# Kernel tuning notes

Hardware: AMD Instinct MI355X
Metric: run time of the kernel (lower is better)

## Reference

```python
"""Hybrid YOCO-style decoder trunk: RG-LRU layers (self-decoder) followed by forgetting-attention layers (cross-decoder).

Inputs:  x (BATCH, SEQ, D_MODEL) float32 residual stream, mem (BATCH, 256, D_MODEL) float32 memory tokens, plus weights.
Output:  (BATCH, SEQ, D_MODEL).
Layers 0..N_A-1 (mixer A): RMSNorm -> one combined projection [lru-x | lru-gate | mem-query] -> causal conv4 + RG-LRU (gelu gated)
  in parallel with 4-head memory cross-attention -> concat -> one output projection -> residual; RMSNorm -> PEER -> residual.
After the last A layer (including its PEER): one shared K / V / forget-gate projection of the stream (QK-normed keys,
  cumulative log forget gates), reused by every B layer.
Layers N_A..DEPTH-1 (mixer B): RMSNorm -> one combined projection [fox-query | mem-query] -> causal forgetting attention
  against the shared K/V in 128-query blocks, in parallel with memory cross-attention -> concat -> one output projection
  -> residual; RMSNorm -> PEER -> residual.
"""
import jax, jax.numpy as jnp
from jax import lax

D_MODEL = 2048
BATCH = 4
SEQ = 4096
DEPTH = 2

HEAD_DIM = 128
MIX_WIDTH = D_MODEL
MEM_WIDTH = D_MODEL // 4
N_MEM_HEADS = MEM_WIDTH // HEAD_DIM
N_MEM = 256
LRU_WIDTH = MIX_WIDTH - MEM_WIDTH
N_LRU_BLOCKS = LRU_WIDTH // HEAD_DIM
FOX_WIDTH = MIX_WIDTH - MEM_WIDTH
N_FOX_HEADS = FOX_WIDTH // HEAD_DIM
CONV_WIDTH = 4
LRU_C = 8.0
BLOCK_Q = 128
PEER_HEADS = 8
N_KEYS = 128
N_EXPERTS = N_KEYS * N_KEYS
PEER_TOPK = 16
D_QUERY = 256
PEER_HALF = D_QUERY // 2
PEER_CHUNK = 128
N_A_LAYERS = (DEPTH + 1) // 2
N_B_LAYERS = DEPTH // 2
RMS_EPS = 1e-6


def rmsnorm(x, g):
    xf = x.astype(jnp.float32)
    y = xf * lax.rsqrt(jnp.mean(xf * xf, axis=-1, keepdims=True) + RMS_EPS)
    return (y * g.astype(jnp.float32)).astype(x.dtype)


def causal_conv(x, w, b):
    c = x.shape[-1]
    y = lax.conv_general_dilated(x, w[:, None, :], window_strides=(1,), padding=((CONV_WIDTH - 1, 0),),
                                 dimension_numbers=('NWC', 'WIO', 'NWC'), feature_group_count=c)
    return y + b


def rg_lru(x, gate_w, gate_b, lam):
    b_, s_, c_ = x.shape
    xb = x.reshape(b_, s_, N_LRU_BLOCKS, HEAD_DIM)
    gates = (jnp.einsum('bsnc,ncg->bsng', xb, gate_w) + gate_b).astype(jnp.float32)
    r = jax.nn.sigmoid(gates[..., :HEAD_DIM]).reshape(b_, s_, c_)
    i = jax.nn.sigmoid(gates[..., HEAD_DIM:]).reshape(b_, s_, c_)
    log_a = -LRU_C * r * jax.nn.softplus(-lam.astype(jnp.float32))
    a = jnp.exp(log_a)
    u = jnp.sqrt(-jnp.expm1(2.0 * log_a)) * (i * x.astype(jnp.float32))

    def combine(left, right):
        a1, b1 = left
        a2, b2 = right
        return a1 * a2, a2 * b1 + b2

    _, h = lax.associative_scan(combine, (a, u), axis=1)
    return h.astype(x.dtype)


def mem_attention(qm, mem_n, w_kv, q_g, k_g):
    b_, s_, _ = qm.shape
    kv = mem_n @ w_kv
    k = rmsnorm(kv[..., :MEM_WIDTH].reshape(b_, N_MEM, N_MEM_HEADS, HEAD_DIM), k_g)
    v = kv[..., MEM_WIDTH:].reshape(b_, N_MEM, N_MEM_HEADS, HEAD_DIM)
    q = rmsnorm(qm.reshape(b_, s_, N_MEM_HEADS, HEAD_DIM), q_g)
    s = jnp.einsum('bshd,bmhd->bhsm', q, k).astype(jnp.float32) * (HEAD_DIM ** -0.5)
    p = jax.nn.softmax(s, axis=-1)
    o = jnp.einsum('bhsm,bmhd->bshd', p.astype(v.dtype), v)
    return o.reshape(b_, s_, MEM_WIDTH)


def shared_kv(x, norm_g, w_kvf, b_f, k_g):
    b_, s_, _ = x.shape
    z = rmsnorm(x, norm_g) @ w_kvf
    k = rmsnorm(z[..., :FOX_WIDTH].reshape(b_, s_, N_FOX_HEADS, HEAD_DIM), k_g)
    v = z[..., FOX_WIDTH:2 * FOX_WIDTH].reshape(b_, s_, N_FOX_HEADS, HEAD_DIM)
    log_f = jax.nn.log_sigmoid((z[..., 2 * FOX_WIDTH:] + b_f).astype(jnp.float32))
    c = jnp.cumsum(log_f, axis=1).transpose(0, 2, 1)
    return k, v, c


def forgetting_attention(q, k, v, c):
    b_, s_, h_, d_ = q.shape
    n_blocks = s_ // BLOCK_Q
    qb = q.reshape(b_, n_blocks, BLOCK_Q, h_, d_).transpose(1, 0, 2, 3, 4)
    cb = c.reshape(b_, h_, n_blocks, BLOCK_Q).transpose(2, 0, 1, 3)
    key_pos = jnp.arange(s_)

    def one_block(args):
        qi, ci, blk = args
        s = jnp.einsum('bqhd,bkhd->bhqk', qi, k).astype(jnp.float32) * (HEAD_DIM ** -0.5)
        s = s + ci[..., :, None] - c[:, :, None, :]
        q_pos = blk * BLOCK_Q + jnp.arange(BLOCK_Q)
        mask = key_pos[None, :] <= q_pos[:, None]
        s = jnp.where(mask, s, -jnp.inf)
        p = jax.nn.softmax(s, axis=-1)
        return jnp.einsum('bhqk,bkhd->bqhd', p.astype(v.dtype), v)

    out = lax.map(one_block, (qb, cb, jnp.arange(n_blocks)))
    return out.transpose(1, 0, 2, 3, 4).reshape(b_, s_, h_ * d_)


def peer(h, w_q, subkeys, u, v):
    b_, s_, d_ = h.shape
    t_ = b_ * s_
    hf = h.reshape(t_, d_)
    q = (hf @ w_q).reshape(t_, PEER_HEADS, 2, PEER_HALF)
    scores = jnp.einsum('thpc,hpkc->thpk', q, subkeys).astype(jnp.float32)
    top_s, top_i = lax.top_k(scores, PEER_TOPK)
    cand_s = top_s[:, :, 0, :, None] + top_s[:, :, 1, None, :]
    cand_i = top_i[:, :, 0, :, None] * N_KEYS + top_i[:, :, 1, None, :]
    best_s, best_j = lax.top_k(cand_s.reshape(t_, PEER_HEADS, PEER_TOPK * PEER_TOPK), PEER_TOPK)
    idx = jnp.take_along_axis(cand_i.reshape(t_, PEER_HEADS, PEER_TOPK * PEER_TOPK), best_j, axis=-1)
    g = jax.nn.softmax(best_s, axis=-1).astype(h.dtype)
    n_sel = PEER_HEADS * PEER_TOPK
    n_chunks = t_ // PEER_CHUNK

    def one_chunk(args):
        xc, ic, gc = args
        act = jax.nn.gelu(jnp.einsum('ced,cd->ce', u[ic], xc))
        return jnp.einsum('ce,ced->cd', gc * act, v[ic])

    out = lax.map(one_chunk, (hf.reshape(n_chunks, PEER_CHUNK, d_),
                              idx.reshape(n_chunks, PEER_CHUNK, n_sel),
                              g.reshape(n_chunks, PEER_CHUNK, n_sel)))
    return out.reshape(b_, s_, d_)


def setup_inputs(seed: int = 0) -> dict:
    key = jax.random.key(seed)
    ks = jax.random.split(key, 32)
    f32 = jnp.float32
    nrm = lambda k, shape, scale: jax.random.normal(k, shape, f32) * scale
    gain = lambda k, shape: 1.0 + 0.02 * jax.random.normal(k, shape, f32)
    a0 = jax.random.uniform(ks[8], (N_A_LAYERS, LRU_WIDTH), f32, 0.9, 0.999) ** (1.0 / LRU_C)
    return {
        "x": nrm(ks[0], (BATCH, SEQ, D_MODEL), 1.0),
        "mem": nrm(ks[1], (BATCH, N_MEM, D_MODEL), 1.0),
        "a_norm_g": gain(ks[2], (N_A_LAYERS, D_MODEL)),
        "a_w_in": nrm(ks[3], (N_A_LAYERS, D_MODEL, 2 * LRU_WIDTH + MEM_WIDTH), D_MODEL ** -0.5),
        "a_conv_w": nrm(ks[4], (N_A_LAYERS, CONV_WIDTH, LRU_WIDTH), CONV_WIDTH ** -0.5),
        "a_conv_b": nrm(ks[5], (N_A_LAYERS, LRU_WIDTH), 0.02),
        "a_gate_w": nrm(ks[6], (N_A_LAYERS, N_LRU_BLOCKS, HEAD_DIM, 2 * HEAD_DIM), HEAD_DIM ** -0.5),
        "a_gate_b": nrm(ks[7], (N_A_LAYERS, N_LRU_BLOCKS, 2 * HEAD_DIM), 0.02),
        "a_lambda": jnp.log(a0) - jnp.log1p(-a0),
        "a_w_out": nrm(ks[9], (N_A_LAYERS, MIX_WIDTH, D_MODEL), MIX_WIDTH ** -0.5),
        "s_norm_g": gain(ks[10], (D_MODEL,)),
        "s_w_kvf": nrm(ks[11], (D_MODEL, 2 * FOX_WIDTH + N_FOX_HEADS), D_MODEL ** -0.5),
        "s_b_f": 2.0 + 0.5 * jax.random.normal(ks[12], (N_FOX_HEADS,), f32),
        "s_k_norm_g": gain(ks[13], (HEAD_DIM,)),
        "b_norm_g": gain(ks[14], (N_B_LAYERS, D_MODEL)),
        "b_w_in": nrm(ks[15], (N_B_LAYERS, D_MODEL, FOX_WIDTH + MEM_WIDTH), D_MODEL ** -0.5),
        "b_q_norm_g": gain(ks[16], (N_B_LAYERS, HEAD_DIM)),
        "b_w_out": nrm(ks[17], (N_B_LAYERS, MIX_WIDTH, D_MODEL), MIX_WIDTH ** -0.5),
        "m_norm_g": gain(ks[18], (DEPTH, D_MODEL)),
        "m_w_kv": nrm(ks[19], (DEPTH, D_MODEL, 2 * MEM_WIDTH), D_MODEL ** -0.5),
        "m_q_norm_g": gain(ks[20], (DEPTH, HEAD_DIM)),
        "m_k_norm_g": gain(ks[21], (DEPTH, HEAD_DIM)),
        "p_norm_g": gain(ks[22], (DEPTH, D_MODEL)),
        "p_w_q": nrm(ks[23], (DEPTH, D_MODEL, PEER_HEADS * D_QUERY), D_MODEL ** -0.5),
        "p_subkeys": nrm(ks[24], (DEPTH, PEER_HEADS, 2, N_KEYS, PEER_HALF), PEER_HALF ** -0.5),
        "p_u": nrm(ks[25], (DEPTH, N_EXPERTS, D_MODEL), D_MODEL ** -0.5),
        "p_v": nrm(ks[26], (DEPTH, N_EXPERTS, D_MODEL), (PEER_HEADS * PEER_TOPK) ** -0.5),
    }


def reference(x, mem, a_norm_g, a_w_in, a_conv_w, a_conv_b, a_gate_w, a_gate_b, a_lambda, a_w_out,
              s_norm_g, s_w_kvf, s_b_f, s_k_norm_g, b_norm_g, b_w_in, b_q_norm_g, b_w_out,
              m_norm_g, m_w_kv, m_q_norm_g, m_k_norm_g, p_norm_g, p_w_q, p_subkeys, p_u, p_v):
    b_, s_, _ = x.shape
    k_sh = v_sh = c_sh = None
    for layer in range(DEPTH):
        mem_n = rmsnorm(mem, m_norm_g[layer])
        if layer < N_A_LAYERS:
            i = layer
            z = rmsnorm(x, a_norm_g[i]) @ a_w_in[i]
            xb = causal_conv(z[..., :LRU_WIDTH], a_conv_w[i], a_conv_b[i])
            yb = z[..., LRU_WIDTH:2 * LRU_WIDTH]
            qm = z[..., 2 * LRU_WIDTH:]
            main = rg_lru(xb, a_gate_w[i], a_gate_b[i], a_lambda[i]) * jax.nn.gelu(yb)
            w_out = a_w_out[i]
        else:
            if layer == N_A_LAYERS:
                k_sh, v_sh, c_sh = shared_kv(x, s_norm_g, s_w_kvf, s_b_f, s_k_norm_g)
            j = layer - N_A_LAYERS
            z = rmsnorm(x, b_norm_g[j]) @ b_w_in[j]
            q = rmsnorm(z[..., :FOX_WIDTH].reshape(b_, s_, N_FOX_HEADS, HEAD_DIM), b_q_norm_g[j])
            qm = z[..., FOX_WIDTH:]
            main = forgetting_attention(q, k_sh, v_sh, c_sh)
            w_out = b_w_out[j]
        mo = mem_attention(qm, mem_n, m_w_kv[layer], m_q_norm_g[layer], m_k_norm_g[layer])
        x = x + jnp.concatenate([main, mo], axis=-1) @ w_out
        x = x + peer(rmsnorm(x, p_norm_g[layer]), p_w_q[layer], p_subkeys[layer], p_u[layer], p_v[layer])
    return x
```

## Files before the change

kernel.hip:

```cpp
#include <hip/hip_runtime.h>
#include <hip/hip_cooperative_groups.h>
#include <cstdio>
#include <cstdint>
namespace cg = cooperative_groups;

#define LAS __attribute__((address_space(3)))
#define GAS __attribute__((address_space(1)))
typedef unsigned short bf16_t;
typedef short bf16x8 __attribute__((ext_vector_type(8)));
typedef short s16x4 __attribute__((ext_vector_type(4)));
typedef float f32x4 __attribute__((ext_vector_type(4)));
typedef float f32x2 __attribute__((ext_vector_type(2)));
typedef float f32x16 __attribute__((ext_vector_type(16)));
typedef unsigned u32x4 __attribute__((ext_vector_type(4)));
typedef unsigned u32x2 __attribute__((ext_vector_type(2)));
typedef _Float16 h2 __attribute__((ext_vector_type(2)));

constexpr int NB = 4, SEQ = 4096, T = NB * SEQ, DM = 2048, LRU = 1536, MEMW = 512, NMEM = 256, NH = 12, HD = 128;
constexpr int NIN0 = 3584, NL1 = 5120, NEXP = 16384, NMROW = NB * NMEM;
constexpr float EPS = 1e-6f;
constexpr int NTHREADS = 512, NWAVES = 8;

constexpr size_t MiB = 1u << 20;
constexpr size_t O_CTL = 0;
constexpr size_t O_WIN0 = 1 * MiB;
constexpr size_t O_WOUT0 = O_WIN0 + 14 * MiB;
constexpr size_t O_WL1 = O_WOUT0 + 8 * MiB;
constexpr size_t O_WOUT1 = O_WL1 + 20 * MiB;
constexpr size_t O_WQ0 = O_WOUT1 + 8 * MiB;
constexpr size_t O_WQ1 = O_WQ0 + 8 * MiB;
constexpr size_t O_WMKV = O_WQ1 + 8 * MiB;
constexpr size_t O_WGATE = O_WMKV + 8 * MiB;
constexpr size_t O_SUBK = O_WGATE + 1 * MiB;
constexpr size_t O_WF = O_SUBK + 1 * MiB;
constexpr size_t O_SMALL = O_WF + 1 * MiB;
constexpr size_t O_RS1 = O_SMALL;
constexpr size_t O_LOGF = O_SMALL + 64 * 1024;
constexpr size_t O_CC = O_LOGF + 768 * 1024;
constexpr size_t O_GG = O_CC + 768 * 1024;
constexpr size_t O_SPL = O_GG + 4096;
constexpr size_t O_TSC = O_SPL + 8192;
constexpr size_t O_ROWSS = O_SMALL + 2 * MiB;
constexpr size_t O_RSP = O_ROWSS + 2 * MiB;
constexpr size_t O_QMSS = O_RSP;
constexpr size_t O_MKSS = O_QMSS + 1 * MiB;
constexpr size_t O_SSL1 = O_MKSS + 1 * MiB;
constexpr size_t O_CARRY = O_SSL1 + 7 * MiB;
constexpr size_t O_MEMN = O_CARRY + 3 * MiB;
constexpr size_t O_MKV = O_MEMN + 8 * MiB;
constexpr size_t O_IDX = O_MKV + 20 * MiB;
constexpr size_t O_GW = O_IDX + 8 * MiB;
constexpr size_t O_TAB = O_GW + 8 * MiB;
constexpr size_t TAB_NIB = (size_t)8 * 16384 * 128, TAB_ONE = TAB_NIB + (size_t)16384 * 16 + 786432;
constexpr size_t O_XS16 = O_TAB + 128 * MiB;
constexpr size_t O_CAT = O_XS16 + 64 * MiB;
constexpr size_t O_ZX = O_CAT + 64 * MiB;
constexpr size_t O_X8 = O_ZX;
constexpr size_t O_GY = O_ZX + 48 * MiB;
constexpr size_t O_LOGFP = O_GY + 48 * MiB;
constexpr size_t O_QM = O_LOGFP;
constexpr size_t O_XC = O_QM + 16 * MiB;
constexpr size_t O_X4 = O_XC;
constexpr size_t O_SX = O_XC + 32 * MiB;
constexpr size_t O_AA = O_XC + 48 * MiB;
constexpr size_t O_PART = O_AA;
constexpr size_t O_UU = O_AA + 96 * MiB;
constexpr size_t O_PK = O_UU;
constexpr size_t O_Q16 = O_UU + 96 * MiB;
constexpr size_t O_ZL1 = O_Q16 + 64 * MiB;
constexpr size_t WS_END = O_ZL1 + 160 * MiB;
static_assert(WS_END <= 1024 * MiB, "workspace map");

__device__ __forceinline__ unsigned cvtpk(float lo, float hi) { unsigned r; asm volatile("v_cvt_pk_bf16_f32 %0, %1, %2" : "=v"(r) : "v"(lo), "v"(hi)); return r; }
__device__ __forceinline__ float bf_lo(unsigned w) { return __uint_as_float(w << 16); }
__device__ __forceinline__ float bf_hi(unsigned w) { return __uint_as_float(w & 0xffff0000u); }
__device__ __forceinline__ float fast_exp(float x) { return __builtin_amdgcn_exp2f(x * 1.4426950408889634f); }
__device__ __forceinline__ float log1p_pos(float y) { const float ser = y * (1.f - y * (0.5f - y * (0.33333334f - 0.25f * y))); const float lg = __builtin_amdgcn_logf(1.f + y) * 0.6931471805599453f; return y < 0.03f ? ser : lg; }
__device__ __forceinline__ float one_minus_exp(float x) { const float ser = -x * (1.f + x * (0.5f + x * (0.16666667f + x * 0.041666668f))); const float big = 1.f - fast_exp(x); return x > -0.03f ? ser : big; }
__device__ __forceinline__ float sigmoidf_(float x) { return __builtin_amdgcn_rcpf(1.f + fast_exp(-x)); }
__device__ __forceinline__ float gelu_tanh(float x) { const float u = x * (1.f + 0.044715f * x * x); return x * __builtin_amdgcn_rcpf(1.f + __builtin_amdgcn_exp2f(u * (-2.f * 0.7978845608028654f * 1.4426950408889634f))); }
template <int CTRL> __device__ __forceinline__ float dppf(float v) { return __int_as_float(__builtin_amdgcn_update_dpp(0, __float_as_int(v), CTRL, 0xF, 0xF, true)); }
__device__ __forceinline__ float xsum16(float v) { auto r = __builtin_amdgcn_permlane16_swap(__float_as_uint(v), __float_as_uint(v), false, false); return __uint_as_float(r[0]) + __uint_as_float(r[1]); }
__device__ __forceinline__ float xsum32(float v) { auto r = __builtin_amdgcn_permlane32_swap(__float_as_uint(v), __float_as_uint(v), false, false); return __uint_as_float(r[0]) + __uint_as_float(r[1]); }
__device__ __forceinline__ float xmax16(float v) { auto r = __builtin_amdgcn_permlane16_swap(__float_as_uint(v), __float_as_uint(v), false, false); return fmaxf(__uint_as_float(r[0]), __uint_as_float(r[1])); }
__device__ __forceinline__ float xmax32(float v) { auto r = __builtin_amdgcn_permlane32_swap(__float_as_uint(v), __float_as_uint(v), false, false); return fmaxf(__uint_as_float(r[0]), __uint_as_float(r[1])); }
__device__ __forceinline__ float wave_sum(float v) {
    v += dppf<0xB1>(v); v += dppf<0x4E>(v); v += dppf<0x141>(v); v += dppf<0x140>(v);
    v = xsum16(v); v = xsum32(v); return v;
}
__device__ __forceinline__ float wave_max(float v) {
    v = fmaxf(v, dppf<0xB1>(v)); v = fmaxf(v, dppf<0x4E>(v)); v = fmaxf(v, dppf<0x141>(v)); v = fmaxf(v, dppf<0x140>(v));
    v = xmax16(v); v = xmax32(v); return v;
}

namespace pg8 {
constexpr int BM = 256, BK = 64, HALF = 128, HTB = HALF * BK * 2, STAGE_BYTES = 8 * HTB, NXCD = 8, WGM = 8;
__host__ __device__ __forceinline__ int lds_byte(int r, int c) { const int st = (r >> 4) * 2 + (c >> 5), rr = r & 15, cc = c & 31, ob = rr * 64 + cc * 2; return st * 1024 + (ob ^ (((ob >> 9) & 1) << 5)); }
__host__ __device__ __forceinline__ void stage_rc(int b, int& R, int& C) { const int st = b / 1024, sb = b % 1024, swz = sb ^ (((sb >> 9) & 1) << 5); R = (st >> 1) * 16 + swz / 64; C = (st & 1) * 32 + (swz % 64) / 2; }
__host__ __device__ __forceinline__ int perm32(int rho) { const int n = rho >> 4, i = rho & 15; return 8 * (i >> 2) + 4 * n + (i & 3); }

struct Unit { int pm, pn; };
struct Gemm { const GAS bf16_t* A; const GAS bf16_t* Bt; int M, N, K, lda, ldb, acol; };

struct StaticOrder {
    int nM, nN, nwg, G, c;
    __device__ void init(int M, int N, int G_, int c_) { nM = M / BM; nN = N / BM; nwg = nM * nN; G = G_; c = c_; }
    __device__ bool next(int i, Unit& u) const {
        const long L = (long)i * G + c; if (L >= nwg) return false;
        int wgid = (int)L; { const int q = nwg / NXCD, r = nwg % NXCD, xcd = wgid % NXCD, off = wgid / NXCD; wgid = (xcd < r ? xcd * (q + 1) : r * (q + 1) + (xcd - r) * q) + off; }
        const int nig = WGM * nN, gid = wgid / nig, fm = gid * WGM, gsz = (nM - fm) < WGM ? (nM - fm) : WGM;
        u.pm = fm + ((wgid % nig) % gsz); u.pn = (wgid % nig) / gsz; return true;
    }
};

typedef int v8i_t __attribute__((ext_vector_type(8)));
typedef int v4i_t __attribute__((ext_vector_type(4)));
template <class Epi, bool FP8>
__device__ __forceinline__ void gemm_phase(LAS unsigned char* lds, const Gemm g, const StaticOrder& S, const Epi& E, const int tid) {
    const int wid = __builtin_amdgcn_readfirstlane(tid >> 6), lane = tid & 63, wr = wid >> 2, wc = wid & 3, fr = lane & 15, fq = lane >> 4;
    const int K = g.K, nt = K / BK;
// ... 828 lines not shown
#pragma unroll
            for (int k = 0; k < 8; ++k) { const int q = (int)rintf(xv[8 * d + k] * qs); const int h = (q + 8) >> 4, l = q - 16 * h; hw |= (unsigned)(h & 15) << (4 * k); lw |= (unsigned)(l & 15) << (4 * k); }
            hp[d] = hw; lp[d] = lw; }
        *(GAS u32x4*)(x4 + ((size_t)t * 64 + F.lane) * 32) = hp; *(GAS u32x4*)(x4 + ((size_t)t * 64 + F.lane) * 32 + 16) = lp;
        if ((F.lane & 7) == 0) sx[(size_t)t * 8 + (F.lane >> 3)] = sc;
#pragma unroll
        for (int c = 0; c < 4; ++c) w[c] = wn[c];
    }
#undef XP_LOAD
}
__device__ __forceinline__ void step_upass(Frame& F, int layer, int G) {
    const int s = blockIdx.x & 7, wk = (blockIdx.x >> 3) * NWAVES + F.wave, nwk = (G >> 3) * NWAVES;
    const GAS unsigned char* UN = F.ws + O_TAB + (size_t)(layer * 2) * TAB_ONE + (size_t)s * NEXP * 128;
    const GAS int* IDX = (const GAS int*)(F.ws + O_IDX); const GAS unsigned char* x4 = F.ws + O_X4 + s * 256; const GAS float* sxp = (const GAS float*)(F.ws + O_SX) + (size_t)s * 8 * T;
    GAS _Float16* part = (GAS _Float16*)(F.ws + O_PART) + (size_t)s * T * 128;
    unsigned lo = (unsigned)F.lane; asm volatile("" : "+v"(lo));
    const unsigned j = lo >> 3, p = lo & 7;
    const int tlast = wk + ((T - 1 - wk) / nwk) * nwk;
#define U_LOADID(ID, t_, q_) do { const int tt_ = (t_) <= tlast ? (t_) : tlast; _Pragma("unroll") for (int b = 0; b < 4; ++b) ID[b] = IDX[(size_t)tt_ * 128 + (q_) * 32 + 8 * b + j]; } while (0)
#define U_LOADX(t_) do { const int tt_ = (t_) <= tlast ? (t_) : tlast; xhn = *(const GAS u32x4*)(x4 + (size_t)tt_ * 2048 + p * 32); xln = *(const GAS u32x4*)(x4 + (size_t)tt_ * 2048 + p * 32 + 16); sxn = sxp[(size_t)p * T + tt_]; } while (0)
#define U_ISSUE(UB, ID) do { _Pragma("unroll") for (int b = 0; b < 4; ++b) UB[b] = *(const GAS u32x4*)(UN + (unsigned)(ID[b] * 128 + (int)p * 16)); } while (0)
#define U_QUARTER(UB, vout, q_) do { _Pragma("unroll") for (int b = 0; b < 4; ++b) { int ah = 0, al = 0; \
            ah = __builtin_amdgcn_sdot8((int)UB[b].x, (int)xh.x, ah, false); al = __builtin_amdgcn_sdot8((int)UB[b].x, (int)xh.y, al, false); \
            ah = __builtin_amdgcn_sdot8((int)UB[b].y, (int)xh.z, ah, false); al = __builtin_amdgcn_sdot8((int)UB[b].y, (int)xh.w, al, false); \
            ah = __builtin_amdgcn_sdot8((int)UB[b].z, (int)xl.x, ah, false); al = __builtin_amdgcn_sdot8((int)UB[b].z, (int)xl.y, al, false); \
            ah = __builtin_amdgcn_sdot8((int)UB[b].w, (int)xl.z, ah, false); al = __builtin_amdgcn_sdot8((int)UB[b].w, (int)xl.w, al, false); \
            const float d = sum8((float)(16 * ah + al) * sxc); vout = (p == (unsigned)(4 * ((q_) & 1) + b)) ? d : vout; } } while (0)
    int idA[4], idB[4]; u32x4 u0[4], u1[4], u2[4], u3[4]; u32x4 xh, xl, xhn, xln; float sxc, sxn;
    U_LOADID(idA, wk, 0); U_LOADID(idB, wk, 1); U_LOADX(wk);
    U_ISSUE(u0, idA); U_LOADID(idA, wk, 2);
    U_ISSUE(u1, idB); U_LOADID(idB, wk, 3);
    U_ISSUE(u2, idA); U_LOADID(idA, wk + nwk, 0);
    xh = xhn; xl = xln; sxc = sxn;
    for (int t = wk; t < T; t += nwk) {
        float v0 = 0.f, v1 = 0.f;
        U_ISSUE(u3, idB); U_LOADID(idB, t + nwk, 1); U_LOADX(t + nwk);
        U_QUARTER(u0, v0, 0);
        U_ISSUE(u0, idA); U_LOADID(idA, t + nwk, 2);
        U_QUARTER(u1, v0, 1);
        U_ISSUE(u1, idB); U_LOADID(idB, t + nwk, 3);
        U_QUARTER(u2, v1, 2);
        U_ISSUE(u2, idA); U_LOADID(idA, t + 2 * nwk, 0);
        U_QUARTER(u3, v1, 3);
        part[(size_t)t * 128 + 8 * p + j] = (_Float16)v0; part[(size_t)t * 128 + 64 + 8 * p + j] = (_Float16)v1;
        xh = xhn; xl = xln; sxc = sxn;
    }
#undef U_LOADID
#undef U_LOADX
#undef U_ISSUE
#undef U_QUARTER
}
__device__ __forceinline__ void step_peer_reduce(Frame& F, int layer) {
    const GAS _Float16* part = (const GAS _Float16*)(F.ws + O_PART); const GAS float* GW = (const GAS float*)(F.ws + O_GW); const GAS int* IDX = (const GAS int*)(F.ws + O_IDX);
    const GAS float* rowss = (const GAS float*)(F.ws + O_ROWSS); GAS unsigned* PK = (GAS unsigned*)(F.ws + O_PK);
    const GAS unsigned char* SU = F.ws + O_TAB + (size_t)(layer * 2) * TAB_ONE + TAB_NIB; const GAS unsigned char* SV = SU + TAB_ONE;
    constexpr int NIT = T * 2;
    struct SA { int id; float gw, rs; float p[8]; }; struct SB { u32x4 su, sv; };
#define RA(X, it_) do { const int ii_ = (it_) < NIT ? (it_) : NIT - 1; const size_t i_ = (size_t)ii_ * 64 + F.lane; X.id = IDX[i_]; X.gw = GW[i_]; X.rs = rowss[(size_t)(ii_ >> 1) * 32 + (F.lane & 31)]; \
        _Pragma("unroll") for (int s = 0; s < 8; ++s) X.p[s] = (float)part[(size_t)s * T * 128 + i_]; } while (0)
#define RB(Y, X) do { Y.su = *(const GAS u32x4*)(SU + (size_t)X.id * 16); Y.sv = *(const GAS u32x4*)(SV + (size_t)X.id * 16); } while (0)
#define RC(X, Y, it_) do { if ((it_) < NIT) { const size_t i_ = (size_t)(it_) * 64 + F.lane; const float r = rsqrtf(wave_sum(X.rs) * (0.5f / DM) + EPS); float d = 0.f; \
        _Pragma("unroll") for (int s = 0; s < 8; ++s) d += X.p[s] * (float)__builtin_bit_cast(_Float16, (unsigned short)(Y.su[s >> 1] >> (16 * (s & 1)))); \
        const float w = X.gw * gelu_tanh(d * r); \
        _Pragma("unroll") for (int s = 0; s < 8; ++s) { const _Float16 ws = (_Float16)(w * (float)__builtin_bit_cast(_Float16, (unsigned short)(Y.sv[s >> 1] >> (16 * (s & 1))))); \
            PK[(size_t)s * T * 128 + i_] = ((unsigned)X.id << 16) | (unsigned)__builtin_bit_cast(unsigned short, ws); } } } while (0)
    SA a0, a1, a2; SB b0, b1;
    RA(a0, F.gw); RA(a1, F.gw + F.ngw); RB(b0, a0);
    for (int it = F.gw; it < NIT; it += F.ngw) {
        RA(a2, it + 2 * F.ngw); RB(b1, a1);
        RC(a0, b0, it);
        a0 = a1; a1 = a2; b0 = b1;
    }
#undef RA
#undef RB
#undef RC
}
__device__ __forceinline__ void step_vpass(Frame& F, int layer, int G, bool dry) {
    const int s = blockIdx.x & 7, wk = (blockIdx.x >> 3) * NWAVES + F.wave, nwk = (G >> 3) * NWAVES;
    const GAS unsigned char* VN = F.ws + O_TAB + (size_t)(layer * 2 + 1) * TAB_ONE + (size_t)s * NEXP * 128;
    const GAS unsigned* PK = (const GAS unsigned*)(F.ws + O_PK) + (size_t)s * T * 128;
    GAS bf16_t* xs = (GAS bf16_t*)(F.ws + O_XS16); GAS float* rsp = (GAS float*)(F.ws + O_RSP);
    unsigned lo = (unsigned)F.lane; asm volatile("" : "+v"(lo));
    const unsigned j = lo >> 3, p = lo & 7;
    const int tlast = wk + ((T - 1 - wk) / nwk) * nwk;
#define V_LOADPK(PKV, t_, q_) do { const int tt_ = (t_) <= tlast ? (t_) : tlast; _Pragma("unroll") for (int b = 0; b < 4; ++b) PKV[b] = PK[(size_t)tt_ * 128 + (q_) * 32 + 8 * b + j]; } while (0)
#define V_ISSUE(VB, PKV) do { _Pragma("unroll") for (int b = 0; b < 4; ++b) VB[b] = *(const GAS u32x4*)(VN + ((PKV[b] >> 16) * 128u + p * 16u)); } while (0)
#define V_CVT4(W, base) do { c_[(base)] = F4(W, 0); c_[(base) + 1] = F4(W, 1); c_[(base) + 2] = F4(W, 2); c_[(base) + 3] = F4(W, 3); } while (0)
#define V_QUARTER(VB, PKV) do { _Pragma("unroll") for (int b = 0; b < 4; ++b) { const _Float16 wl = __builtin_bit_cast(_Float16, (unsigned short)(PKV[b] & 0xffffu)); const h2 wl2 = {wl, wl}; h2 c_[16]; \
            V_CVT4(VB[b].x, 0); V_CVT4(VB[b].y, 4); V_CVT4(VB[b].z, 8); V_CVT4(VB[b].w, 12); \
            __builtin_amdgcn_sched_barrier(0); \
            _Pragma("unroll") for (int k = 0; k < 16; ++k) oh[k] = wl2 * c_[k] + oh[k]; \
            __builtin_amdgcn_sched_barrier(0); } } while (0)
    unsigned pk0[4], pk1[4], pk2[4], pk3[4], pkn[4]; u32x4 v0[4], v1[4], v2[4], v3[4];
    V_LOADPK(pk0, wk, 0); V_LOADPK(pk1, wk, 1); V_LOADPK(pk2, wk, 2); V_LOADPK(pkn, wk, 3);
    V_ISSUE(v0, pk0); V_ISSUE(v1, pk1); V_ISSUE(v2, pk2);
    for (int t = wk; t < T; t += nwk) {
#pragma unroll
        for (int b = 0; b < 4; ++b) pk3[b] = pkn[b];
        V_ISSUE(v3, pk3); V_LOADPK(pkn, t + nwk, 0);
        GAS bf16_t* xb = xs + (size_t)t * DM + s * 256 + p * 32 + j * 4;
        f32x4 x2; { const u32x2 w = *(const GAS u32x2*)xb; x2 = (f32x4){bf_lo(w.x), bf_hi(w.x), bf_lo(w.y), bf_hi(w.y)}; }
        h2 oh[16];
#pragma unroll
        for (int i = 0; i < 16; ++i) oh[i] = (h2){(_Float16)0.f, (_Float16)0.f};
        V_QUARTER(v0, pk0);
#pragma unroll
        for (int b = 0; b < 4; ++b) pk0[b] = pkn[b];
        V_ISSUE(v0, pk0); V_LOADPK(pkn, t + nwk, 1);
        V_QUARTER(v1, pk1);
#pragma unroll
        for (int b = 0; b < 4; ++b) pk1[b] = pkn[b];
        V_ISSUE(v1, pk1); V_LOADPK(pkn, t + nwk, 2);
        V_QUARTER(v2, pk2);
#pragma unroll
        for (int b = 0; b < 4; ++b) pk2[b] = pkn[b];
        V_ISSUE(v2, pk2); V_LOADPK(pkn, t + nwk, 3);
        V_QUARTER(v3, pk3);
#pragma unroll
        for (int i = 0; i < 16; ++i) { unsigned u = __builtin_bit_cast(unsigned, oh[i]);
            h2 a = as_h2(u) + as_h2((unsigned)__builtin_amdgcn_update_dpp(0, (int)u, 0x128, 0xF, 0xF, true)); u = __builtin_bit_cast(unsigned, a);
            { auto r = __builtin_amdgcn_permlane16_swap(u, u, false, false); a = as_h2(r[0]) + as_h2(r[1]); u = __builtin_bit_cast(unsigned, a); }
            { auto r = __builtin_amdgcn_permlane32_swap(u, u, false, false); a = as_h2(r[0]) + as_h2(r[1]); }
            oh[i] = a; }
        h2 o0 = oh[0], o1 = oh[1];
#pragma unroll
        for (int c = 1; c < 8; ++c) { o0 = (j == (unsigned)c) ? oh[2 * c] : o0; o1 = (j == (unsigned)c) ? oh[2 * c + 1] : o1; }
        x2[0] += (float)o0.x; x2[1] += (float)o0.y; x2[2] += (float)o1.x; x2[3] += (float)o1.y;
        if (layer == 1 && !dry) *(GAS f32x4*)(F.out + (size_t)t * DM + s * 256 + p * 32 + j * 4) = x2;
        if (layer == 0 && !dry) {
            { u32x2 o; o.x = cvtpk(x2[0], x2[1]); o.y = cvtpk(x2[2], x2[3]); *(GAS u32x2*)xb = o; }
            const float sst = wave_sum((x2[0] * x2[0] + x2[1] * x2[1]) + (x2[2] * x2[2] + x2[3] * x2[3]));
            if (lo == 0) rsp[(size_t)t * 8 + s] = sst;
        }
    }
#undef V_LOADPK
#undef V_ISSUE
#undef V_CVT4
#undef V_QUARTER
}
#undef F4
#undef H2F
__device__ __forceinline__ void step_logf(Frame& F, LAS unsigned char* lds) {
    const GAS bf16_t* xs = (const GAS bf16_t*)(F.ws + O_XS16); const GAS float* rsp = (const GAS float*)(F.ws + O_RSP); GAS float* logf = (GAS float*)(F.ws + O_LOGF);
    const GAS float* wf = (const GAS float*)(F.ws + O_WF); LAS float* wl = (LAS float*)lds;
    for (int i = F.tid; i < NH * DM / 4; i += NTHREADS) *(LAS f32x4*)(wl + 4 * i) = *(const GAS f32x4*)(wf + 4 * i);
    __syncthreads();
    const int tlast = F.gw + ((T - 1 - F.gw) / F.ngw) * F.ngw;
    unsigned lo = (unsigned)F.lane; asm volatile("" : "+v"(lo));
#define LF_LOAD(W, Q, t_) do { const int tt_ = (t_) <= tlast ? (t_) : tlast; _Pragma("unroll") for (int c = 0; c < 8; ++c) W[c] = *(const GAS u32x2*)(xs + (size_t)tt_ * DM + c * 256 + lo * 4); Q = lo < 8 ? rsp[(size_t)tt_ * 8 + lo] : 0.f; } while (0)
    u32x2 w[8], wn[8]; float q, qn;
    LF_LOAD(w, q, F.gw);
    for (int t = F.gw; t < T; t += F.ngw) {
        LF_LOAD(wn, qn, t + F.ngw);
        asm volatile("" : "+v"(lo));
        const float r1 = rsqrtf(wave_sum(q) * (1.f / DM) + EPS);
        float mine = 0.f;
#pragma unroll 2
        for (int h = 0; h < NH; ++h) { float d = 0.f;
#pragma unroll
            for (int c = 0; c < 8; ++c) { const f32x4 g = *(const LAS f32x4*)(wl + h * DM + c * 256 + lo * 4);
                d += (bf_lo(w[c].x) * g[0] + bf_hi(w[c].x) * g[1]) + (bf_lo(w[c].y) * g[2] + bf_hi(w[c].y) * g[3]); }
            d = wave_sum(d); mine = (lo == (unsigned)h) ? d : mine; }
        if (lo < (unsigned)NH) { const float z = mine * r1 + F.in(I_SBF)[lo];
            logf[((size_t)(t / SEQ) * NH + lo) * SEQ + (t % SEQ)] = fminf(z, 0.f) - log1p_pos(fast_exp(-fabsf(z))); }
#pragma unroll
        for (int c = 0; c < 8; ++c) w[c] = wn[c];
        q = qn;
    }
#undef LF_LOAD
    __syncthreads();
}

#define XB_TMO      128
#define XB_XCNT(j)  (256  + 64 * (j))
#define XB_XSUB(j)  (1280 + 64 * (j))
#define XB_XGEN(j)  (2304 + 64 * (j))
#define XB_TOP      3328
#define XB_TOPGEN   3392
#define XCD_BAR_WORDS 3456
#define XB_SPIN_CAP (1u << 20)
__device__ __forceinline__ unsigned xb_ld(unsigned* p)              { return __hip_atomic_load(p, __ATOMIC_RELAXED, __HIP_MEMORY_SCOPE_AGENT); }
__device__ __forceinline__ unsigned xb_add(unsigned* p, unsigned v) { return __hip_atomic_fetch_add(p, v, __ATOMIC_RELAXED, __HIP_MEMORY_SCOPE_AGENT); }
__device__ __forceinline__ unsigned xb_xcc_id() { return (unsigned)__builtin_amdgcn_s_getreg((3 << 11) | 20) & 0xFu; }
#define XB_SPIN(cond, bar) do { unsigned _sp = 0; while (cond) { __builtin_amdgcn_s_sleep(1); \
    if ((++_sp & 255u) == 0u) { if (xb_ld(&(bar)[XB_TMO])) break; if (_sp > XB_SPIN_CAP) { atomicAdd(&(bar)[XB_TMO], 1u); break; } } } } while (0)
struct XcdBarrier { unsigned* bar; unsigned x; volatile LAS unsigned* st; };
__device__ __forceinline__ XcdBarrier xcd_barrier_post(unsigned* bar, volatile LAS unsigned* st) {
    XcdBarrier b; b.bar = bar; b.x = xb_xcc_id(); b.st = st;
    if (threadIdx.x == 0) (void)xb_add(&bar[XB_XCNT(b.x)], 1u);
    return b;
}
// ... 89 lines not shown
            }
            pg8::StaticOrder S; S.init(g.M, g.N, G, (int)((blockIdx.x + G - shift) % G));
#ifndef DIS_GEMM
            { int tg_; MAKE_TID(tg_);
              pg8::gemm_phase<Epi, false>((LAS unsigned char*)lds, g, S, E, tg_); }
#endif
            if (st == ST_G_MKV1 && blockIdx.x >= 160) { MAKE_FRAME(F); convert_tables(F, 1, 0, CONV1_SPLIT, (blockIdx.x - 160) * NWAVES + F.wave, (G - 160) * NWAVES); }
        } else if ((ATTN_STEPS >> st) & 1u) {
            const int nun = st == ST_A_FOX ? 3 : 1;
            for (int ui = 0; ui < nun; ++ui) {
                att::BlockRef r;
                if (st == ST_A_FOX) {
                    const int i = blockIdx.x, x = i & 15, bh = (i >> 4) + 16 * ui, qb = ui == 0 ? x : (ui == 1 ? 15 - x : ((x * 5 + 3) & 15));
                    const int b = bh / NH, h = bh % NH; const size_t row0 = (size_t)b * SEQ + qb * 256;
                    const GAS bf16_t* z = (const GAS bf16_t*)(ws + O_ZL1);
                    r.Q = z + row0 * NL1 + 3072 + h * 128; r.K = z + (size_t)b * SEQ * NL1 + h * 128; r.V = z + (size_t)b * SEQ * NL1 + 1536 + h * 128;
                    r.O = (GAS bf16_t*)(ws + O_CAT) + row0 * DM + h * 128;
                    const GAS float* ss = (const GAS float*)(ws + O_SSL1);
                    r.qss = ss + row0 * 112 + (12 + h) * 4; r.kss = ss + (size_t)b * SEQ * 112 + h * 4; r.cc = (const GAS float*)(ws + O_CC) + (size_t)bh * SEQ; r.gg = (const GAS float*)(ws + O_GG) + 384;
                    r.P0 = qb * 256; r.skv = SEQ;
                } else {
                    const int l = st == ST_A_MEM0 ? 0 : 1; const int i = blockIdx.x, qblk = i >> 2, h = i & 3, b = qblk >> 4; const size_t row0 = (size_t)qblk * 256;
                    r.Q = (const GAS bf16_t*)(ws + O_ZL1) + row0 * NL1 + 4608 + h * 128; r.qss = (const GAS float*)(ws + O_SSL1) + row0 * 112 + (24 + h) * 4;
                    const GAS bf16_t* kv = (const GAS bf16_t*)(ws + O_MKV) + ((size_t)l * NMROW + b * NMEM) * NL1;
                    r.K = kv + h * 128; r.V = kv + 512 + h * 128; r.kss = (const GAS float*)(ws + O_MKSS) + ((size_t)l * NMROW + b * NMEM) * 112 + h * 4;
                    r.O = (GAS bf16_t*)(ws + O_CAT) + row0 * DM + LRU + h * 128; r.cc = nullptr; r.gg = (const GAS float*)(ws + O_GG) + 128 * (1 + l);
                    r.P0 = SEQ; r.skv = NMEM;
                }
                att::Seam S;
                int tid_u; MAKE_TID(tid_u);
#ifndef DIS_ATTN
                if (st == ST_A_FOX) { att::attn_prime(r, (char*)lds, S, tid_u); att::attn_block(r, (char*)lds, S, tid_u); }
                else att::mem_attn_unit(r, (char*)lds, tid_u);
#endif
            }
        } else {
            MAKE_FRAME(F);
            switch (st) {
#ifndef DIS_MISC
            case ST_PROLOGUE: step_prologue(F, (LAS unsigned char*)lds); break;
            case ST_CONV: step_conv(F); break;
            case ST_SCAN1: step_scan1(F); break;
            case ST_SCAN2: step_scan2(F); break;
#endif
#ifndef DIS_TOPK
            case ST_TOPK0: step_topk(F, (LAS unsigned char*)lds, 0); break;
            case ST_TOPK1: step_topk(F, (LAS unsigned char*)lds, 1); break;
#endif
#ifndef DIS_GATHER
            case ST_UPASS0: step_upass(F, 0, G); break;
            case ST_UPASS1: step_upass(F, 1, G); break;
            case ST_PRED0: step_peer_reduce(F, 0); break;
            case ST_PRED1: step_peer_reduce(F, 1); break;
            case ST_VPASS0: step_vpass(F, 0, G, rep + 1 < nrep); break;
            case ST_VPASS1: step_vpass(F, 1, G, rep + 1 < nrep); break;
#endif
#ifndef DIS_MISC
            case ST_CPREFIX: step_cprefix(F, (LAS unsigned char*)lds); convert_tables(F, 1, G > 160 ? CONV1_SPLIT : 0, 2 * NEXP, F.gw, F.ngw); break;
#endif
            default: break;
            }
        }
        if (rep + 1 < nrep) xcd_barrier(gbar, wave_s);
      }
        if (((SYNC_AFTER >> st) & 1u) && st + 1 < args.hi) xcd_barrier(gbar, wave_s);
    }
}

#ifndef N_LAUNCH_MODE
#define N_LAUNCH_MODE 1
#endif
extern "C" void kernel_launch(void* const* d_in, const int* in_sizes, int n_in, void* d_out, int out_size, void* d_ws, size_t ws_size, hipStream_t stream) {
    static int grid = 0;
    if (grid == 0) {
        if (n_in != N_IN || in_sizes[0] != T * DM || out_size != T * DM || ws_size < WS_END) {
            fprintf(stderr, "kernel_launch: unexpected shapes (n_in %d, in0 %d, out %d, ws %zu, need %zu)\n", n_in, n_in > 0 ? in_sizes[0] : -1, out_size, ws_size, (size_t)WS_END); grid = -1; return; }
        int dev = 0, cus = 0, per_cu = 0;
        hipGetDevice(&dev); hipDeviceGetAttribute(&cus, hipDeviceAttributeMultiprocessorCount, dev);
        hipFuncSetAttribute((const void*)yoco_fwd, hipFuncAttributeMaxDynamicSharedMemorySize, LDS_BYTES);
        hipOccupancyMaxActiveBlocksPerMultiprocessor(&per_cu, (const void*)yoco_fwd, NTHREADS, LDS_BYTES);
        if (per_cu < 1) { fprintf(stderr, "kernel_launch: occupancy query says %d blocks per CU\n", per_cu); grid = -1; return; }
        grid = cus - cus % 8;
        (void)hipGetLastError();
    }
    if (grid < 0) return;
    Args a{};
    for (int i = 0; i < N_IN; ++i) a.in[i] = (const float*)d_in[i];
    a.out = (float*)d_out; a.ws = (unsigned char*)d_ws;
    if (hipMemsetAsync((char*)d_ws + O_CTL, 0, 65536, stream) != hipSuccess) { fprintf(stderr, "kernel_launch: memset of the barrier words failed\n"); return; }
    if (N_LAUNCH_MODE == 1) {
        a.lo = 0; a.hi = N_STEPS;
        hipLaunchKernelGGL(yoco_fwd, dim3(grid), dim3(NTHREADS), LDS_BYTES, stream, a);
        hipError_t e = hipPeekAtLastError();
        if (e != hipSuccess) fprintf(stderr, "launch failed: %s (grid %d)\n", hipGetErrorString(e), grid);
    } else {
        int lo = 0;
        for (int s = 0; s < N_STEPS; ++s) {
            if (((SYNC_AFTER >> s) & 1u) || s == N_STEPS - 1) {
                a.lo = lo; a.hi = s + 1; lo = s + 1;
                void* params[] = {&a};
                hipError_t e = hipLaunchCooperativeKernel((const void*)yoco_fwd, dim3(grid), dim3(NTHREADS), params, LDS_BYTES, stream);
                if (e != hipSuccess) { fprintf(stderr, "launch failed: %s\n", hipGetErrorString(e)); break; }
            }
        }
    }
}
```

Baseline: 2.793 ms.

## Compute PEER value gather-sum with FP8 scaled MFMA via LDS transpose

```diff
diff --git a/kernel.hip b/kernel.hip
--- a/kernel.hip
+++ b/kernel.hip
@@ -65,7 +65,7 @@
 constexpr size_t O_AA = O_XC + 48 * MiB;
 constexpr size_t O_PART = O_AA;
 constexpr size_t O_UU = O_AA + 96 * MiB;
-constexpr size_t O_PK = O_UU;
+constexpr size_t O_W8 = O_UU;
 constexpr size_t O_Q16 = O_UU + 96 * MiB;
 constexpr size_t O_ZL1 = O_Q16 + 64 * MiB;
 constexpr size_t WS_END = O_ZL1 + 160 * MiB;
@@ -1000,7 +1000,7 @@
 }
 __device__ __forceinline__ void step_peer_reduce(Frame& F, int layer) {
     const GAS _Float16* part = (const GAS _Float16*)(F.ws + O_PART); const GAS float* GW = (const GAS float*)(F.ws + O_GW); const GAS int* IDX = (const GAS int*)(F.ws + O_IDX);
-    const GAS float* rowss = (const GAS float*)(F.ws + O_ROWSS); GAS unsigned* PK = (GAS unsigned*)(F.ws + O_PK);
+    const GAS float* rowss = (const GAS float*)(F.ws + O_ROWSS); GAS unsigned char* W8 = F.ws + O_W8;
     const GAS unsigned char* SU = F.ws + O_TAB + (size_t)(layer * 2) * TAB_ONE + TAB_NIB; const GAS unsigned char* SV = SU + TAB_ONE;
     constexpr int NIT = T * 2;
     struct SA { int id; float gw, rs; float p[8]; }; struct SB { u32x4 su, sv; };
@@ -1009,9 +1009,9 @@
 #define RB(Y, X) do { Y.su = *(const GAS u32x4*)(SU + (size_t)X.id * 16); Y.sv = *(const GAS u32x4*)(SV + (size_t)X.id * 16); } while (0)
 #define RC(X, Y, it_) do { if ((it_) < NIT) { const size_t i_ = (size_t)(it_) * 64 + F.lane; const float r = rsqrtf(wave_sum(X.rs) * (0.5f / DM) + EPS); float d = 0.f; \
         _Pragma("unroll") for (int s = 0; s < 8; ++s) d += X.p[s] * (float)__builtin_bit_cast(_Float16, (unsigned short)(Y.su[s >> 1] >> (16 * (s & 1)))); \
-        const float w = X.gw * gelu_tanh(d * r); \
-        _Pragma("unroll") for (int s = 0; s < 8; ++s) { const _Float16 ws = (_Float16)(w * (float)__builtin_bit_cast(_Float16, (unsigned short)(Y.sv[s >> 1] >> (16 * (s & 1))))); \
-            PK[(size_t)s * T * 128 + i_] = ((unsigned)X.id << 16) | (unsigned)__builtin_bit_cast(unsigned short, ws); } } } while (0)
+        const float w = X.gw * gelu_tanh(d * r) * 256.f; \
+        _Pragma("unroll") for (int s = 0; s < 8; ++s) { const float ws = w * (float)__builtin_bit_cast(_Float16, (unsigned short)(Y.sv[s >> 1] >> (16 * (s & 1)))); \
+            W8[(size_t)s * T * 128 + i_] = (unsigned char)(__builtin_amdgcn_cvt_pk_fp8_f32(ws, 0.f, 0, false) & 0xff); } } } while (0)
     SA a0, a1, a2; SB b0, b1;
     RA(a0, F.gw); RA(a1, F.gw + F.ngw); RB(b0, a0);
     for (int it = F.gw; it < NIT; it += F.ngw) {
@@ -1023,68 +1023,69 @@
 #undef RB
 #undef RC
 }
-__device__ __forceinline__ void step_vpass(Frame& F, int layer, int G, bool dry) {
+__device__ __forceinline__ void step_vpass(Frame& F, int layer, int G, bool dry, LAS unsigned char* lds) {
+    typedef pg8::v8i_t v8i_t;
     const int s = blockIdx.x & 7, wk = (blockIdx.x >> 3) * NWAVES + F.wave, nwk = (G >> 3) * NWAVES;
     const GAS unsigned char* VN = F.ws + O_TAB + (size_t)(layer * 2 + 1) * TAB_ONE + (size_t)s * NEXP * 128;
-    const GAS unsigned* PK = (const GAS unsigned*)(F.ws + O_PK) + (size_t)s * T * 128;
+    const GAS int* IDX = (const GAS int*)(F.ws + O_IDX); const GAS unsigned char* W8 = F.ws + O_W8 + (size_t)s * T * 128;
     GAS bf16_t* xs = (GAS bf16_t*)(F.ws + O_XS16); GAS float* rsp = (GAS float*)(F.ws + O_RSP);
     unsigned lo = (unsigned)F.lane; asm volatile("" : "+v"(lo));
-    const unsigned j = lo >> 3, p = lo & 7;
+    const unsigned j = lo >> 3, p = lo & 7, c = lo & 15, kq = lo >> 4;
+    LAS unsigned char* img = lds + F.wave * 16384;
+    LAS unsigned char* wrp = img + j * 128 + ((p ^ j) << 4);
+    const unsigned rdrow = (unsigned)(size_t)img + (32 * kq + c) * 128, csw = (c & 7) << 4;
     const int tlast = wk + ((T - 1 - wk) / nwk) * nwk;
-#define V_LOADPK(PKV, t_, q_) do { const int tt_ = (t_) <= tlast ? (t_) : tlast; _Pragma("unroll") for (int b = 0; b < 4; ++b) PKV[b] = PK[(size_t)tt_ * 128 + (q_) * 32 + 8 * b + j]; } while (0)
-#define V_ISSUE(VB, PKV) do { _Pragma("unroll") for (int b = 0; b < 4; ++b) VB[b] = *(const GAS u32x4*)(VN + ((PKV[b] >> 16) * 128u + p * 16u)); } while (0)
-#define V_CVT4(W, base) do { c_[(base)] = F4(W, 0); c_[(base) + 1] = F4(W, 1); c_[(base) + 2] = F4(W, 2); c_[(base) + 3] = F4(W, 3); } while (0)
-#define V_QUARTER(VB, PKV) do { _Pragma("unroll") for (int b = 0; b < 4; ++b) { const _Float16 wl = __builtin_bit_cast(_Float16, (unsigned short)(PKV[b] & 0xffffu)); const h2 wl2 = {wl, wl}; h2 c_[16]; \
-            V_CVT4(VB[b].x, 0); V_CVT4(VB[b].y, 4); V_CVT4(VB[b].z, 8); V_CVT4(VB[b].w, 12); \
-            __builtin_amdgcn_sched_barrier(0); \
-            _Pragma("unroll") for (int k = 0; k < 16; ++k) oh[k] = wl2 * c_[k] + oh[k]; \
-            __builtin_amdgcn_sched_barrier(0); } } while (0)
-    unsigned pk0[4], pk1[4], pk2[4], pk3[4], pkn[4]; u32x4 v0[4], v1[4], v2[4], v3[4];
-    V_LOADPK(pk0, wk, 0); V_LOADPK(pk1, wk, 1); V_LOADPK(pk2, wk, 2); V_LOADPK(pkn, wk, 3);
-    V_ISSUE(v0, pk0); V_ISSUE(v1, pk1); V_ISSUE(v2, pk2);
+#define V_LOADID(ID, t_, q_) do { const int tt_ = (t_) <= tlast ? (t_) : tlast; _Pragma("unroll") for (int b = 0; b < 4; ++b) ID[b] = IDX[(size_t)tt_ * 128 + (q_) * 32 + 8 * b + j]; } while (0)
+#define V_LOADW(t_) do { const int tt_ = (t_) <= tlast ? (t_) : tlast; wn0 = *(const GAS u32x4*)(W8 + (size_t)tt_ * 128 + kq * 16); wn1 = *(const GAS u32x4*)(W8 + (size_t)tt_ * 128 + 64 + kq * 16); } while (0)
+#define V_ISSUE(VB, ID) do { _Pragma("unroll") for (int b = 0; b < 4; ++b) VB[b] = *(const GAS u32x4*)(VN + (unsigned)(ID[b] * 128 + (int)p * 16)); } while (0)
+#define V_WRITE(VB, q_) do { _Pragma("unroll") for (int b = 0; b < 4; ++b) *(LAS u32x4*)(wrp + (4 * (q_) + b) * 1024) = VB[b]; } while (0)
+#define TR4(dst, va, off) asm volatile("ds_read_b64_tr_b4 %0, %1 offset:%2" : "=&v"(dst) : "v"(va), "i"(off) : "memory")
+#define V_MM(cc) do { const unsigned va0 = rdrow + (((cc) << 4) ^ csw), va1 = rdrow + ((((cc) + 1) << 4) ^ csw); u32x2 t00, t01, t10, t11, t20, t21, t30, t31; \
+        TR4(t00, va0, 0); TR4(t01, va0, 2048); TR4(t10, va0, 8); TR4(t11, va0, 2056); TR4(t20, va1, 0); TR4(t21, va1, 2048); TR4(t30, va1, 8); TR4(t31, va1, 2056); \
+        asm volatile("s_waitcnt lgkmcnt(0)" ::: "memory"); __builtin_amdgcn_sched_barrier(0); \
+        acc[2 * (cc)] = __builtin_amdgcn_mfma_scale_f32_16x16x128_f8f6f4((v8i_t){(int)t00.x, (int)t00.y, (int)t01.x, (int)t01.y, 0, 0, 0, 0}, bop, zero4, 4, 0, 0, 127, 0, 119); \
+        acc[2 * (cc) + 1] = __builtin_amdgcn_mfma_scale_f32_16x16x128_f8f6f4((v8i_t){(int)t10.x, (int)t10.y, (int)t11.x, (int)t11.y, 0, 0, 0, 0}, bop, zero4, 4, 0, 0, 127, 0, 119); \
+        acc[2 * (cc) + 2] = __builtin_amdgcn_mfma_scale_f32_16x16x128_f8f6f4((v8i_t){(int)t20.x, (int)t20.y, (int)t21.x, (int)t21.y, 0, 0, 0, 0}, bop, zero4, 4, 0, 0, 127, 0, 119); \
+        acc[2 * (cc) + 3] = __builtin_amdgcn_mfma_scale_f32_16x16x128_f8f6f4((v8i_t){(int)t30.x, (int)t30.y, (int)t31.x, (int)t31.y, 0, 0, 0, 0}, bop, zero4, 4, 0, 0, 127, 0, 119); } while (0)
+    int idA[4], idB[4]; u32x4 v0[4], v1[4], v2[4], v3[4]; u32x4 w0, w1, wn0, wn1;
+    V_LOADID(idA, wk, 0); V_LOADID(idB, wk, 1); V_LOADW(wk);
+    V_ISSUE(v0, idA); V_LOADID(idA, wk, 2);
+    V_ISSUE(v1, idB); V_LOADID(idB, wk, 3);
+    V_ISSUE(v2, idA); V_LOADID(idA, wk + nwk, 0);
+    w0 = wn0; w1 = wn1;
     for (int t = wk; t < T; t += nwk) {
-#pragma unroll
-        for (int b = 0; b < 4; ++b) pk3[b] = pkn[b];
-        V_ISSUE(v3, pk3); V_LOADPK(pkn, t + nwk, 0);
-        GAS bf16_t* xb = xs + (size_t)t * DM + s * 256 + p * 32 + j * 4;
+        V_ISSUE(v3, idB); V_LOADID(idB, t + nwk, 1); V_LOADW(t + nwk);
+        GAS bf16_t* xb = xs + (size_t)t * DM + s * 256 + c * 16 + kq * 4;
         f32x4 x2; { const u32x2 w = *(const GAS u32x2*)xb; x2 = (f32x4){bf_lo(w.x), bf_hi(w.x), bf_lo(w.y), bf_hi(w.y)}; }
-        h2 oh[16];
-#pragma unroll
-        for (int i = 0; i < 16; ++i) oh[i] = (h2){(_Float16)0.f, (_Float16)0.f};
-        V_QUARTER(v0, pk0);
-#pragma unroll
-        for (int b = 0; b < 4; ++b) pk0[b] = pkn[b];
-        V_ISSUE(v0, pk0); V_LOADPK(pkn, t + nwk, 1);
-        V_QUARTER(v1, pk1);
-#pragma unroll
-        for (int b = 0; b < 4; ++b) pk1[b] = pkn[b];
-        V_ISSUE(v1, pk1); V_LOADPK(pkn, t + nwk, 2);
-        V_QUARTER(v2, pk2);
-#pragma unroll
-        for (int b = 0; b < 4; ++b) pk2[b] = pkn[b];
-        V_ISSUE(v2, pk2); V_LOADPK(pkn, t + nwk, 3);
-        V_QUARTER(v3, pk3);
-#pragma unroll
-        for (int i = 0; i < 16; ++i) { unsigned u = __builtin_bit_cast(unsigned, oh[i]);
-            h2 a = as_h2(u) + as_h2((unsigned)__builtin_amdgcn_update_dpp(0, (int)u, 0x128, 0xF, 0xF, true)); u = __builtin_bit_cast(unsigned, a);
-            { auto r = __builtin_amdgcn_permlane16_swap(u, u, false, false); a = as_h2(r[0]) + as_h2(r[1]); u = __builtin_bit_cast(unsigned, a); }
-            { auto r = __builtin_amdgcn_permlane32_swap(u, u, false, false); a = as_h2(r[0]) + as_h2(r[1]); }
-            oh[i] = a; }
-        h2 o0 = oh[0], o1 = oh[1];
-#pragma unroll
-        for (int c = 1; c < 8; ++c) { o0 = (j == (unsigned)c) ? oh[2 * c] : o0; o1 = (j == (unsigned)c) ? oh[2 * c + 1] : o1; }
-        x2[0] += (float)o0.x; x2[1] += (float)o0.y; x2[2] += (float)o1.x; x2[3] += (float)o1.y;
-        if (layer == 1 && !dry) *(GAS f32x4*)(F.out + (size_t)t * DM + s * 256 + p * 32 + j * 4) = x2;
+        V_WRITE(v0, 0);
+        V_ISSUE(v0, idA); V_LOADID(idA, t + nwk, 2);
+        V_WRITE(v1, 1);
+        V_ISSUE(v1, idB); V_LOADID(idB, t + nwk, 3);
+        V_WRITE(v2, 2);
+        V_ISSUE(v2, idA); V_LOADID(idA, t + 2 * nwk, 0);
+        V_WRITE(v3, 3);
+        const v8i_t bop = {(int)w0.x, (int)w0.y, (int)w0.z, (int)w0.w, (int)w1.x, (int)w1.y, (int)w1.z, (int)w1.w};
+        const f32x4 zero4 = {0.f, 0.f, 0.f, 0.f};
+        f32x4 acc[16];
+        V_MM(0); V_MM(2); V_MM(4); V_MM(6);
+        f32x4 o = acc[0];
+#pragma unroll
+        for (int m = 1; m < 16; ++m) o = (c == (unsigned)m) ? acc[m] : o;
+        x2 += o;
+        if (layer == 1 && !dry) *(GAS f32x4*)(F.out + (size_t)t * DM + s * 256 + c * 16 + kq * 4) = x2;
         if (layer == 0 && !dry) {
-            { u32x2 o; o.x = cvtpk(x2[0], x2[1]); o.y = cvtpk(x2[2], x2[3]); *(GAS u32x2*)xb = o; }
+            { u32x2 ow; ow.x = cvtpk(x2[0], x2[1]); ow.y = cvtpk(x2[2], x2[3]); *(GAS u32x2*)xb = ow; }
             const float sst = wave_sum((x2[0] * x2[0] + x2[1] * x2[1]) + (x2[2] * x2[2] + x2[3] * x2[3]));
             if (lo == 0) rsp[(size_t)t * 8 + s] = sst;
         }
-    }
-#undef V_LOADPK
+        w0 = wn0; w1 = wn1;
+    }
+#undef V_LOADID
+#undef V_LOADW
 #undef V_ISSUE
-#undef V_CVT4
-#undef V_QUARTER
+#undef V_WRITE
+#undef TR4
+#undef V_MM
 }
 #undef F4
 #undef H2F
@@ -1280,8 +1281,8 @@
             case ST_UPASS1: step_upass(F, 1, G); break;
             case ST_PRED0: step_peer_reduce(F, 0); break;
             case ST_PRED1: step_peer_reduce(F, 1); break;
-            case ST_VPASS0: step_vpass(F, 0, G, rep + 1 < nrep); break;
-            case ST_VPASS1: step_vpass(F, 1, G, rep + 1 < nrep); break;
+            case ST_VPASS0: step_vpass(F, 0, G, rep + 1 < nrep, (LAS unsigned char*)lds); break;
+            case ST_VPASS1: step_vpass(F, 1, G, rep + 1 < nrep, (LAS unsigned char*)lds); break;
 #endif
 #ifndef DIS_MISC
             case ST_CPREFIX: step_cprefix(F, (LAS unsigned char*)lds); convert_tables(F, 1, G > 160 ? CONV1_SPLIT : 0, 2 * NEXP, F.gw, F.ngw); break;
```

New measurement: 2.593 ms. -7.2%, faster.
